# Kernel tuning notes

Measured on AMD Instinct MI355X. Metric: run time of the kernel, lower is better.

## Reference

```python
import math
import jax, jax.numpy as jnp
from jax import lax
import numpy as np

D_MODEL = 1024
BATCH = 2
SEQ = 8192
DEPTH = 4

N_MIXERS = 3
HEAD_DIM = 64
D_FF = 2816
RMS_EPS = 1e-6
BLOCK = 128
NEG_INF = -1e30
FFN_HALF = 0.5

A_GROUPS = ((128, 1), (512, 4), (2048, 16))
A_HEADS = D_MODEL // HEAD_DIM
A_IN = len(A_GROUPS) * 3 * A_HEADS * HEAD_DIM
B_HEADS = D_MODEL // (2 * HEAD_DIM)
B_IN = 3 * D_MODEL
C_HEADS = D_MODEL // HEAD_DIM
C_KV_HEADS = C_HEADS // 8
C_WINDOW = 128
C_IN = (C_HEADS + 2 * C_KV_HEADS) * HEAD_DIM

N_A = (DEPTH + 2) // 3
N_B = (DEPTH + 1) // 3
N_C = DEPTH // 3


def rms_norm(x, g):
    xf = x.astype(jnp.float32)
    y = xf * lax.rsqrt(jnp.mean(xf * xf, axis=-1, keepdims=True) + RMS_EPS)
    return (y * g.astype(jnp.float32)).astype(x.dtype)


def alibi_slopes(n_heads):
    return jnp.asarray(np.array([2.0 ** (-8.0 * (h + 1) / n_heads) for h in range(n_heads)], dtype=np.float32))


def swiglu(x, w_gate, w_up, w_down):
    return (jax.nn.silu(x @ w_gate) * (x @ w_up)) @ w_down


def diff_lambda_init(layer_idx):
    return 0.8 - 0.6 * math.exp(-0.3 * layer_idx)


def banded_attention(q, k, v, slopes, max_dist, sinks=None):
    b, l, hq, dh = q.shape
    hkv = k.shape[2]
    g = hq // hkv
    nb = -(-l // BLOCK)
    pad = nb * BLOCK - l
    padl = lambda t: jnp.pad(t, ((0, 0), (0, pad), (0, 0), (0, 0)))
    qb = padl(q).reshape(b, nb, BLOCK, hkv, g, dh)
    kb = padl(k).reshape(b, nb, BLOCK, hkv, dh)
    vb = padl(v).reshape(b, nb, BLOCK, hkv, dh)

    def with_prev(t):
        prev = jnp.pad(t, ((0, 0), (1, 0), (0, 0), (0, 0), (0, 0)))[:, :nb]
        return jnp.concatenate([prev, t], axis=2)

    kw, vw = with_prev(kb), with_prev(vb)
    scores = jnp.einsum('bnqhgd,bnkhd->bnhgqk', qb, kw).astype(jnp.float32) * (dh ** -0.5)
    kj = jnp.arange(2 * BLOCK)[None, :]
    dist = (jnp.arange(BLOCK)[:, None] + BLOCK) - kj
    key_pos = jnp.arange(nb)[:, None, None] * BLOCK - BLOCK + kj[None]
    valid = (dist >= 0) & (dist <= max_dist) & (key_pos >= 0)
    sl = slopes.astype(jnp.float32).reshape(hkv, g, 1, 1)
    scores = scores - sl * dist.astype(jnp.float32)
    scores = jnp.where(valid[None, :, None, None], scores, NEG_INF)
    m = jnp.max(scores, axis=-1)
    if sinks is not None:
        sink = sinks.astype(jnp.float32).reshape(1, 1, hkv, g, 1)
        m = jnp.maximum(m, sink)
    p = jnp.exp(scores - m[..., None])
    denom = jnp.sum(p, axis=-1)
    if sinks is not None:
        denom = denom + jnp.exp(sink - m)
    o = jnp.einsum('bnhgqk,bnkhd->bnqhgd', p / denom[..., None], vw.astype(jnp.float32))
    lse = m + jnp.log(denom)
    o = o.reshape(b, nb * BLOCK, hq, dh)[:, :l]
    lse = lse.transpose(0, 1, 4, 2, 3).reshape(b, nb * BLOCK, hq)[:, :l]
    return o, lse


def dilated_attention(h, w_in, w_out):
    b, s, _ = h.shape
    proj = (h @ w_in).reshape(b, s, len(A_GROUPS), 3, A_HEADS, HEAD_DIM)
    slopes = alibi_slopes(A_HEADS)
    outs, lses = [], []
    for gi, (window, dil) in enumerate(A_GROUPS):
        def to_classes(t):
            return t.reshape(b, s // dil, dil, A_HEADS, HEAD_DIM).transpose(0, 2, 1, 3, 4).reshape(b * dil, s // dil, A_HEADS, HEAD_DIM)
        q, k, v = (to_classes(proj[:, :, gi, c]) for c in range(3))
        o, lse = banded_attention(q, k, v, slopes * dil, window // dil)
        outs.append(o.reshape(b, dil, s // dil, A_HEADS, HEAD_DIM).transpose(0, 2, 1, 3, 4).reshape(b, s, A_HEADS, HEAD_DIM))
        lses.append(lse.reshape(b, dil, s // dil, A_HEADS).transpose(0, 2, 1, 3).reshape(b, s, A_HEADS))
    wts = jax.nn.softmax(jnp.stack(lses, axis=0), axis=0)
    o = jnp.sum(wts[..., None] * jnp.stack(outs, axis=0), axis=0)
    return o.reshape(b, s, A_HEADS * HEAD_DIM).astype(h.dtype) @ w_out


def diff_attention(h, w_in, w_out, lam, subln_g, lambda_init):
    b, s, _ = h.shape
    proj = h @ w_in
    q = proj[..., :D_MODEL].reshape(b, s, B_HEADS, 2, HEAD_DIM)
    k = proj[..., D_MODEL:2 * D_MODEL].reshape(b, s, B_HEADS, 2, HEAD_DIM)
    v = proj[..., 2 * D_MODEL:].reshape(b, s, B_HEADS, 2 * HEAD_DIM)
    lamf = lam.astype(jnp.float32)
    lam_full = jnp.exp(jnp.sum(lamf[0] * lamf[1])) - jnp.exp(jnp.sum(lamf[2] * lamf[3])) + lambda_init
    slopes = alibi_slopes(B_HEADS)[:, None, None, None]
    nb = s // BLOCK
    qb = q.reshape(b, nb, BLOCK, B_HEADS, 2, HEAD_DIM).transpose(1, 0, 2, 3, 4, 5)
    kpos = jnp.arange(s)
    scale = HEAD_DIM ** -0.5

    def block_fn(args):
        qblk, n = args
        qpos = n * BLOCK + jnp.arange(BLOCK)
        sc = jnp.einsum('bqhcd,bkhcd->bhcqk', qblk, k).astype(jnp.float32) * scale
        dist = qpos[:, None] - kpos[None, :]
        sc = jnp.where(dist >= 0, sc - slopes * dist.astype(jnp.float32), NEG_INF)
        p = jax.nn.softmax(sc, axis=-1)
        a = p[:, :, 0] - lam_full * p[:, :, 1]
        return jnp.einsum('bhqk,bkhe->bqhe', a, v.astype(jnp.float32))

    o = lax.map(block_fn, (qb, jnp.arange(nb)))
    o = o.transpose(1, 0, 2, 3, 4).reshape(b, s, B_HEADS, 2 * HEAD_DIM)
    o = rms_norm(o, subln_g) * (1.0 - lambda_init)
    return o.reshape(b, s, D_MODEL).astype(h.dtype) @ w_out


def swa_sink_attention(h, w_in, b_in, w_out, sinks):
    b, s, _ = h.shape
    proj = h @ w_in + b_in
    nq, nk = C_HEADS * HEAD_DIM, C_KV_HEADS * HEAD_DIM
    q = proj[..., :nq].reshape(b, s, C_HEADS, HEAD_DIM)
    k = proj[..., nq:nq + nk].reshape(b, s, C_KV_HEADS, HEAD_DIM)
    v = proj[..., nq + nk:].reshape(b, s, C_KV_HEADS, HEAD_DIM)
    o, _ = banded_attention(q, k, v, alibi_slopes(C_HEADS), C_WINDOW - 1, sinks)
    return o.reshape(b, s, nq).astype(h.dtype) @ w_out


def setup_inputs(seed: int = 0) -> dict:
    key = jax.random.key(seed)
    ks = jax.random.split(key, 16)
    nrm = lambda k, shape, sc: jax.random.normal(k, shape, jnp.float32) * sc
    return {
        "x": nrm(ks[0], (BATCH, SEQ, D_MODEL), 1.0),
        "norm_pre": 1.0 + nrm(ks[1], (DEPTH, 3, D_MODEL), 0.02),
        "norm_post": 1.0 + nrm(ks[2], (DEPTH, 3, D_MODEL), 0.02),
        "ffn_w_gate": nrm(ks[3], (DEPTH, 2, D_MODEL, D_FF), D_MODEL ** -0.5),
        "ffn_w_up": nrm(ks[4], (DEPTH, 2, D_MODEL, D_FF), D_MODEL ** -0.5),
        "ffn_w_down": nrm(ks[5], (DEPTH, 2, D_FF, D_MODEL), D_FF ** -0.5),
        "a_w_in": nrm(ks[6], (N_A, D_MODEL, A_IN), D_MODEL ** -0.5),
        "a_w_out": nrm(ks[7], (N_A, A_HEADS * HEAD_DIM, D_MODEL), (A_HEADS * HEAD_DIM) ** -0.5),
        "b_w_in": nrm(ks[8], (N_B, D_MODEL, B_IN), D_MODEL ** -0.5),
        "b_w_out": nrm(ks[9], (N_B, D_MODEL, D_MODEL), D_MODEL ** -0.5),
        "b_lambda": nrm(ks[10], (N_B, 4, HEAD_DIM), 0.1),
        "b_subln": 1.0 + nrm(ks[11], (N_B, 2 * HEAD_DIM), 0.02),
        "c_w_in": nrm(ks[12], (N_C, D_MODEL, C_IN), D_MODEL ** -0.5),
        "c_b_in": nrm(ks[13], (N_C, C_IN), 0.02),
        "c_w_out": nrm(ks[14], (N_C, C_HEADS * HEAD_DIM, D_MODEL), (C_HEADS * HEAD_DIM) ** -0.5),
        "c_sinks": nrm(ks[15], (N_C, C_HEADS), 0.5),
    }


def reference(x, norm_pre, norm_post, ffn_w_gate, ffn_w_up, ffn_w_down, a_w_in, a_w_out, b_w_in, b_w_out, b_lambda, b_subln, c_w_in, c_b_in, c_w_out, c_sinks):
    for i in range(DEPTH):
        f = swiglu(rms_norm(x, norm_pre[i, 0]), ffn_w_gate[i, 0], ffn_w_up[i, 0], ffn_w_down[i, 0])
        x = x + FFN_HALF * rms_norm(f, norm_post[i, 0])
        hn = rms_norm(x, norm_pre[i, 1])
        kind, j = i % N_MIXERS, i // N_MIXERS
        if kind == 0:
            m = dilated_attention(hn, a_w_in[j], a_w_out[j])
        elif kind == 1:
            m = diff_attention(hn, b_w_in[j], b_w_out[j], b_lambda[j], b_subln[j], diff_lambda_init(i))
        else:
            m = swa_sink_attention(hn, c_w_in[j], c_b_in[j], c_w_out[j], c_sinks[j])
        x = x + rms_norm(m, norm_post[i, 1])
        f = swiglu(rms_norm(x, norm_pre[i, 2]), ffn_w_gate[i, 1], ffn_w_up[i, 1], ffn_w_down[i, 1])
        x = x + FFN_HALF * rms_norm(f, norm_post[i, 2])
    return x
```

## Files before the change

### kernel.hip

```cpp
#include <hip/hip_runtime.h>
#include <hip/hip_cooperative_groups.h>
#include <cstdio>
#include <cstdint>
#include <cmath>
__device__ __forceinline__ int opaque_tid() { int t = threadIdx.x; asm volatile("" : "+v"(t)); return t; }
namespace pg8 {
#define PG8_LAS __attribute__((address_space(3)))
typedef unsigned short bf16_t;
typedef short bf16x8 __attribute__((ext_vector_type(8)));
typedef float f32x4 __attribute__((ext_vector_type(4)));
typedef unsigned u32x4 __attribute__((ext_vector_type(4)));
constexpr int BM = 256, BK = 64, HALF = 128, HTB = HALF * BK * 2  , STAGE_BYTES = 8 * HTB, NXCD = 8, WGM = 8;

__host__ __device__ __forceinline__ int lds_byte(int r, int c) { const int st = (r >> 4) * 2 + (c >> 5), rr = r & 15, cc = c & 31, ob = rr * 64 + cc * 2; return st * 1024 + (ob ^ (((ob >> 9) & 1) << 5)); }
__host__ __device__ __forceinline__ void stage_rc(int b, int& R, int& C) { const int st = b / 1024, sb = b % 1024, swz = sb ^ (((sb >> 9) & 1) << 5); R = (st >> 1) * 16 + swz / 64; C = (st & 1) * 32 + (swz % 64) / 2; }
__host__ __device__ __forceinline__ int perm32(int rho) { const int n = rho >> 4, i = rho & 15; return 8 * (i >> 2) + 4 * n + (i & 3); }

struct Unit { int pm, pn; };
struct Gemm { const bf16_t* A; const bf16_t* Bt; int M, N, K; };

struct StaticOrder {
    int nM, nN, nwg, G, c;
    __host__ __device__ void init(int M, int N, int G_, int c_) { nM = M / BM; nN = N / BM; nwg = nM * nN; G = G_; c = c_; }
    __host__ __device__ bool next(int i, Unit& u) const {
        const long L = (long)i * G + c; if (L >= nwg) return false;
        int wgid = (int)L; { const int q = nwg / NXCD, r = nwg % NXCD, xcd = wgid % NXCD, off = wgid / NXCD; wgid = (xcd < r ? xcd * (q + 1) : r * (q + 1) + (xcd - r) * q) + off; }
        const int nig = WGM * nN, gid = wgid / nig, fm = gid * WGM, gsz = (nM - fm) < WGM ? (nM - fm) : WGM;
        u.pm = fm + ((wgid % nig) % gsz); u.pn = (wgid % nig) / gsz; return true;
    }
    __device__ __forceinline__ void a_ready(const Unit&) const {}
    __device__ __forceinline__ void done(const Unit&) const {}
};


typedef float f32x2 __attribute__((ext_vector_type(2)));
typedef __bf16 bf16x2_t __attribute__((ext_vector_type(2)));
__device__ __forceinline__ unsigned cvt_pk_bf16(float lo, float hi) { f32x2 v = {lo, hi}; bf16x2_t b = __builtin_convertvector(v, bf16x2_t); return __builtin_bit_cast(unsigned, b); }

struct EpiProj {
    static constexpr bool PERM = true, AFTER_DRAIN = false;
    bf16_t* O; int ldc; const float* bias; float qscale;
    __device__ __forceinline__ void operator()(const f32x4 (&acc)[2][2][4][2], const Unit& u, int wr, int wc, int fr, int fq) const {
        const int row0 = u.pm * BM + wr * 64 + fr; const int colt = u.pn * BM;
        const float sc = (((colt >> 10) % 3) == 0) ? qscale : 1.f;
        const int col0 = colt + wc * 32 + 8 * fq;
        f32x4 bv[2][2];
#pragma unroll
        for (int bj = 0; bj < 2; ++bj)
#pragma unroll
            for (int n = 0; n < 2; ++n) bv[bj][n] = bias ? *(const f32x4*)(bias + col0 + bj * HALF + 4 * n) : (f32x4){0.f, 0.f, 0.f, 0.f};
#pragma unroll
        for (int ai = 0; ai < 2; ++ai)
#pragma unroll
            for (int m = 0; m < 4; ++m) { bf16_t* rowp = O + (size_t)(row0 + ai * HALF + m * 16) * ldc + col0;
#pragma unroll
                for (int bj = 0; bj < 2; ++bj) { f32x4 v0 = (acc[ai][bj][m][0] + bv[bj][0]) * sc, v1 = (acc[ai][bj][m][1] + bv[bj][1]) * sc;
                    u32x4 w; w.x = cvt_pk_bf16(v0[0], v0[1]); w.y = cvt_pk_bf16(v0[2], v0[3]); w.z = cvt_pk_bf16(v1[0], v1[1]); w.w = cvt_pk_bf16(v1[2], v1[3]);
                    *(u32x4*)(rowp + bj * HALF) = w; } }
    }
};

struct EpiSwiGLU {
    static constexpr bool PERM = true, AFTER_DRAIN = false;
    bf16_t* O; int ldc;
    __device__ __forceinline__ void operator()(const f32x4 (&acc)[2][2][4][2], const Unit& u, int wr, int wc, int fr, int fq) const {
        const int row0 = u.pm * BM + wr * 64 + fr; const int col0 = u.pn * HALF + wc * 32 + 8 * fq;
#pragma unroll
        for (int ai = 0; ai < 2; ++ai)
#pragma unroll
            for (int m = 0; m < 4; ++m) { bf16_t* rowp = O + (size_t)(row0 + ai * HALF + m * 16) * ldc + col0;
                float r[8];
#pragma unroll
                for (int n = 0; n < 2; ++n)
#pragma unroll
                    for (int j = 0; j < 4; ++j) { const float g = acc[ai][0][m][n][j], up = acc[ai][1][m][n][j];
                        const float e = __builtin_amdgcn_exp2f(g * -1.4426950408889634f);
                        r[n * 4 + j] = g * __builtin_amdgcn_rcpf(1.f + e) * up; }
                u32x4 w; w.x = cvt_pk_bf16(r[0], r[1]); w.y = cvt_pk_bf16(r[2], r[3]); w.z = cvt_pk_bf16(r[4], r[5]); w.w = cvt_pk_bf16(r[6], r[7]);
                *(u32x4*)rowp = w; }
    }
};

struct EpiF32Stats {
    static constexpr bool PERM = false, AFTER_DRAIN = false;
    float* F; int ldc; float* stats;
    __device__ __forceinline__ void operator()(const f32x4 (&acc)[2][2][4][2], const Unit& u, int wr, int wc, int fr, int fq) const {
        const int row0 = u.pm * BM + wr * 64 + fr; const int col0 = u.pn * BM + wc * 32 + 4 * fq;
#pragma unroll
        for (int ai = 0; ai < 2; ++ai)
#pragma unroll
            for (int m = 0; m < 4; ++m) { const int row = row0 + ai * HALF + m * 16; float* rowp = F + (size_t)row * ldc + col0; float s = 0.f;
#pragma unroll
                for (int bj = 0; bj < 2; ++bj)
#pragma unroll
                    for (int n = 0; n < 2; ++n) { const f32x4 v = acc[ai][bj][m][n]; s += (v[0] * v[0] + v[1] * v[1]) + (v[2] * v[2] + v[3] * v[3]); *(f32x4*)(rowp + bj * HALF + n * 16) = v; }
                s += __shfl_xor(s, 16); s += __shfl_xor(s, 32);
                if (fq == 0) stats[(size_t)row * 16 + u.pn * 4 + wc] = s; }
    }
};
template <class Epi, class Sched, bool ALIGN_EPI = false, bool SP2 = false>
__device__ __forceinline__ void gemm_phase(PG8_LAS unsigned char* lds, const Gemm g, const Sched& S, const Epi& E) {
    const int tid = opaque_tid(), wid = __builtin_amdgcn_readfirstlane(tid >> 6), lane = tid & 63, wr = wid >> 2, wc = wid & 3, fr = lane & 15, fq = lane >> 4;
    const int K = g.K, nt = K / BK;
    unsigned voffA[2], voffB[2];
#pragma unroll
    for (int i = 0; i < 2; ++i) { int R, C; stage_rc(tid * 16 + i * 8192, R, C); const int Rb = Epi::PERM ? ((R & ~31) + perm32(R & 31)) : R;
        voffA[i] = (unsigned)(R * K + C) * 2u; voffB[i] = (unsigned)(Rb * K + C) * 2u; }
    const size_t kstep = (size_t)(BK * 2);
    const size_t hstep = (size_t)HALF * K * 2;
    const size_t tstep = 2 * hstep;
    const unsigned ldsw = (unsigned)wid * 1024u;
    const int aoff = lds_byte(wr * 64 + fr, fq * 8), boff = lds_byte(wc * 32 + fr, fq * 8);
#define PG8_SA(b, h) (((b) * 2 + (h)) * HTB)
#define PG8_SB(b, h) ((4 + (b) * 2 + (h)) * HTB)
#define PG8_STAGE(bufoff, gbase, voff) do { _Pragma("unroll") for (int _i = 0; _i < 2; ++_i) \
        __builtin_amdgcn_global_load_lds((const unsigned*)((const char*)(gbase) + (voff)[_i]), (PG8_LAS unsigned*)(lds + (bufoff) + ldsw + _i * 8192), 16, 0, 0); } while (0)
#define PG8_LDA(dst, b, h) do { _Pragma("unroll") for (int m = 0; m < 4; ++m) _Pragma("unroll") for (int k = 0; k < 2; ++k) dst[m][k] = *(const PG8_LAS bf16x8*)(lds + PG8_SA(b, h) + aoff + m * 2048 + k * 1024); } while (0)
#define PG8_LDB(dst, b, h) do { _Pragma("unroll") for (int n = 0; n < 2; ++n) _Pragma("unroll") for (int k = 0; k < 2; ++k) dst[n][k] = *(const PG8_LAS bf16x8*)(lds + PG8_SB(b, h) + boff + n * 2048 + k * 1024); } while (0)
#define PG8_MMA(ai, bj, At, Bt) do { __builtin_amdgcn_s_setprio(1); _Pragma("unroll") for (int m = 0; m < 4; ++m) _Pragma("unroll") for (int n = 0; n < 2; ++n) _Pragma("unroll") for (int k = 0; k < 2; ++k) \
        acc[ai][bj][m][n] = __builtin_amdgcn_mfma_f32_16x16x32_bf16(Bt[n][k], At[m][k], acc[ai][bj][m][n], 0, 0, 0); __builtin_amdgcn_s_setprio(0); } while (0)
#define PG8_WAIT_V(n) asm volatile("s_waitcnt vmcnt(" #n ")" ::: "memory")
#define PG8_WAIT_L(n) asm volatile("s_waitcnt lgkmcnt(" #n ")" ::: "memory")
#define PG8_BAR __builtin_amdgcn_s_barrier()
#define PG8_SCHED __builtin_amdgcn_sched_barrier(0)
    Unit cur, nxt; int ui = 0;
    if (!S.next(0, cur)) return;
    f32x4 acc[2][2][4][2];
#pragma unroll
    for (int a = 0; a < 2; ++a)
#pragma unroll
        for (int b = 0; b < 2; ++b)
#pragma unroll
            for (int m = 0; m < 4; ++m)
#pragma unroll
                for (int n = 0; n < 2; ++n) acc[a][b][m][n] = (f32x4){0.f, 0.f, 0.f, 0.f};
    bf16x8 At[4][2], B0[2][2], B1[2][2];
    const char* cA = (const char*)g.A + (size_t)cur.pm * tstep; const char* cB = (const char*)g.Bt + (size_t)cur.pn * tstep;
    S.a_ready(cur);
    if constexpr (SP2) {
        PG8_STAGE(PG8_SB(0, 0), cB, voffB); PG8_STAGE(PG8_SB(0, 1), cB + hstep, voffB); PG8_STAGE(PG8_SA(0, 0), cA, voffA); PG8_STAGE(PG8_SA(0, 1), cA + hstep, voffA);
        if (wr == 1) PG8_BAR;
        PG8_WAIT_V(2); PG8_BAR;
        PG8_STAGE(PG8_SB(1, 0), cB + kstep, voffB); PG8_STAGE(PG8_SA(1, 0), cA + kstep, voffA); PG8_STAGE(PG8_SB(1, 1), cB + hstep + kstep, voffB);
        PG8_WAIT_V(6); PG8_BAR;
    } else {
        PG8_STAGE(PG8_SB(0, 0), cB, voffB); PG8_STAGE(PG8_SA(0, 0), cA, voffA); PG8_STAGE(PG8_SB(0, 1), cB + hstep, voffB); PG8_STAGE(PG8_SA(0, 1), cA + hstep, voffA);
        if (wr == 1) PG8_BAR;
        PG8_WAIT_V(4); PG8_BAR;
        PG8_STAGE(PG8_SB(1, 0), cB + kstep, voffB); PG8_STAGE(PG8_SA(1, 0), cA + kstep, voffA); PG8_STAGE(PG8_SB(1, 1), cB + hstep + kstep, voffB);
        PG8_WAIT_V(6); PG8_BAR;
    }
    for (;;) {
        const bool has_next = S.next(ui + 1, nxt);
        const char* nA = has_next ? (const char*)g.A + (size_t)nxt.pm * tstep : cA; const char* nB = has_next ? (const char*)g.Bt + (size_t)nxt.pn * tstep : cB;
        for (int t = 0; t < nt; t += 2) {
            const bool last = (t == nt - 2);
            const char* a1 = cA + (size_t)(t + 1) * kstep;
            const char* a2 = last ? nA : cA + (size_t)(t + 2) * kstep; const char* b2 = last ? nB : cB + (size_t)(t + 2) * kstep;
            const char* a3 = a2 + kstep; const char* b3 = b2 + kstep;
            if (last && has_next) S.a_ready(nxt);
            if constexpr (SP2) {
            PG8_LDB(B0, 0, 0); PG8_LDB(B1, 0, 1); PG8_SCHED; PG8_LDA(At, 0, 0); PG8_STAGE(PG8_SA(1, 1), a1 + hstep, voffA);
            PG8_WAIT_V(8); PG8_WAIT_L(0); PG8_BAR; PG8_MMA(0, 0, At, B0); PG8_MMA(0, 1, At, B1); PG8_BAR; PG8_SCHED;
            PG8_LDA(At, 0, 1); PG8_STAGE(PG8_SB(0, 0), b2, voffB); PG8_STAGE(PG8_SB(0, 1), b2 + hstep, voffB); PG8_STAGE(PG8_SA(0, 0), a2, voffA);
            PG8_WAIT_V(8); PG8_WAIT_L(0); PG8_BAR; PG8_MMA(1, 0, At, B0); PG8_MMA(1, 1, At, B1); PG8_BAR; PG8_SCHED;
            PG8_LDB(B0, 1, 0); PG8_LDB(B1, 1, 1); PG8_SCHED; PG8_LDA(At, 1, 0); PG8_STAGE(PG8_SA(0, 1), a2 + hstep, voffA);
            PG8_WAIT_V(8); PG8_WAIT_L(0); PG8_BAR; PG8_MMA(0, 0, At, B0); PG8_MMA(0, 1, At, B1); PG8_BAR; PG8_SCHED;
            PG8_LDA(At, 1, 1); PG8_STAGE(PG8_SB(1, 0), b3, voffB); PG8_STAGE(PG8_SB(1, 1), b3 + hstep, voffB); PG8_STAGE(PG8_SA(1, 0), a3, voffA);
            PG8_WAIT_V(8); PG8_WAIT_L(0); PG8_BAR; PG8_MMA(1, 0, At, B0); PG8_MMA(1, 1, At, B1); PG8_BAR; PG8_SCHED;
            } else {
            PG8_LDB(B0, 0, 0); PG8_SCHED; PG8_LDA(At, 0, 0); PG8_STAGE(PG8_SA(1, 1), a1 + hstep, voffA);
            PG8_WAIT_L(8); PG8_BAR; PG8_WAIT_L(0); PG8_MMA(0, 0, At, B0); PG8_BAR; PG8_SCHED;
            PG8_LDB(B1, 0, 1); PG8_STAGE(PG8_SB(0, 0), b2, voffB);
            PG8_BAR; PG8_WAIT_L(0); PG8_MMA(0, 1, At, B1); PG8_BAR;
            PG8_LDA(At, 0, 1); PG8_STAGE(PG8_SA(0, 0), a2, voffA);
            PG8_BAR; PG8_WAIT_L(0); PG8_MMA(1, 0, At, B0); PG8_BAR; PG8_SCHED;
            PG8_STAGE(PG8_SB(0, 1), b2 + hstep, voffB);
            PG8_WAIT_V(6); PG8_BAR; PG8_MMA(1, 1, At, B1); PG8_BAR;
            PG8_LDB(B0, 1, 0); PG8_SCHED; PG8_LDA(At, 1, 0); PG8_STAGE(PG8_SA(0, 1), a2 + hstep, voffA);
            PG8_WAIT_L(8); PG8_BAR; PG8_WAIT_L(0); PG8_MMA(0, 0, At, B0); PG8_BAR; PG8_SCHED;
            PG8_LDB(B1, 1, 1); PG8_STAGE(PG8_SB(1, 0), b3, voffB);
            PG8_BAR; PG8_WAIT_L(0); PG8_MMA(0, 1, At, B1); PG8_BAR;
            PG8_LDA(At, 1, 1); PG8_STAGE(PG8_SA(1, 0), a3, voffA);
            PG8_BAR; PG8_WAIT_L(0); PG8_MMA(1, 0, At, B0); PG8_BAR; PG8_SCHED;
            PG8_STAGE(PG8_SB(1, 1), b3 + hstep, voffB);
            PG8_WAIT_V(6); PG8_BAR; PG8_MMA(1, 1, At, B1); PG8_BAR;
            }
        }
        if constexpr (ALIGN_EPI) { if (wr == 0) PG8_BAR; }
        if constexpr (!Epi::AFTER_DRAIN) { E(acc, cur, wr, wc, fr, fq); S.done(cur); }
        if (!has_next) break;
#pragma unroll
        for (int a = 0; a < 2; ++a)
#pragma unroll
            for (int b = 0; b < 2; ++b)
#pragma unroll
                for (int m = 0; m < 4; ++m)
#pragma unroll
                    for (int n = 0; n < 2; ++n) acc[a][b][m][n] = (f32x4){0.f, 0.f, 0.f, 0.f};
        cur = nxt; cA = nA; cB = nB; ++ui;
        if constexpr (ALIGN_EPI) { if (wr == 1) PG8_BAR; }
    }
    PG8_WAIT_V(0);
    if constexpr (!ALIGN_EPI) { if (wr == 0) PG8_BAR; }
    PG8_BAR;
    if constexpr (Epi::AFTER_DRAIN) { E.fused(acc, cur, wr, wc, fr, fq, lds, wid, lane); S.done(cur); }
#undef PG8_SA
#undef PG8_SB
#undef PG8_STAGE
#undef PG8_LDA
#undef PG8_LDB
#undef PG8_MMA
#undef PG8_WAIT_V
#undef PG8_WAIT_L
#undef PG8_BAR
#undef PG8_SCHED
}
}

namespace att {
typedef unsigned short bf16_t;
typedef short bf16x8 __attribute__((ext_vector_type(8)));
typedef short s16x4 __attribute__((ext_vector_type(4)));
typedef float f32x16 __attribute__((ext_vector_type(16)));
typedef float f32x4 __attribute__((ext_vector_type(4)));
typedef unsigned u32x4 __attribute__((ext_vector_type(4)));
typedef unsigned u32x2 __attribute__((ext_vector_type(2)));
#define ATT_LAS __attribute__((address_space(3)))
constexpr int KROWB = 144;
constexpr int VROWB = 136;
constexpr int KBYTES = 64 * KROWB;
template <int DV> struct Geo { static constexpr int VBYTES = DV * VROWB, BUF = KBYTES + VBYTES; };
typedef __bf16 bf16x2_t __attribute__((ext_vector_type(2)));
typedef float f32x2 __attribute__((ext_vector_type(2)));
__device__ __forceinline__ unsigned pk2(float lo, float hi) { f32x2 v = {lo, hi}; bf16x2_t b = __builtin_convertvector(v, bf16x2_t); return __builtin_bit_cast(unsigned, b); }
__device__ __forceinline__ int crow(int r, int hi) { return (r & 3) + 8 * (r >> 2) + 4 * hi; }

template <int DV>
__device__ __forceinline__ void core(ATT_LAS unsigned char* lds, const bf16_t* __restrict__ qp, const bf16_t* __restrict__ kp, const bf16_t* __restrict__ vp, long stride,
                                     int n0, int kt_lo, int kt_hi, int max_dist, float slope2, f32x16 (&o)[DV / 32], float& m, float& l) {
    const int tid = opaque_tid(), lane = tid & 63, l32 = lane & 31, hi = lane >> 5; const int wid = __builtin_amdgcn_readfirstlane(tid >> 6);
    const int wq0 = n0 + wid * 32, qi = wq0 + l32;
    bf16x8 qf[4];
#pragma unroll
    for (int s = 0; s < 4; ++s) qf[s] = *(const bf16x8*)(qp + (long)qi * stride + s * 16 + hi * 8);
#pragma unroll
    for (int d0 = 0; d0 < DV / 32; ++d0)
#pragma unroll
        for (int r = 0; r < 16; ++r) o[d0][r] = 0.f;
    const int kkey = tid >> 3, kch = tid & 7;
    const bf16_t* kg = kp + (long)kkey * stride + kch * 8;
    const bf16_t* vg = vp + (long)lane * stride + wid * 8;
    const long tstep = 64 * stride;
    u32x4 kreg, vreg[DV / 64];
    kreg = *(const u32x4*)(kg + (long)kt_lo * tstep);
#pragma unroll
    for (int j = 0; j < DV / 64; ++j) vreg[j] = *(const u32x4*)(vg + (long)kt_lo * tstep + j * 64);
    int cur = 0;
    for (int kt = kt_lo; kt < kt_hi; ++kt) {
        ATT_LAS unsigned char* Kb = lds + cur * Geo<DV>::BUF; ATT_LAS unsigned char* Vb = Kb + KBYTES;
        *(ATT_LAS u32x4*)(Kb + kkey * KROWB + kch * 16) = kreg;
#pragma unroll
        for (int j = 0; j < DV / 64; ++j) {
            const int dbase = (wid + 8 * j) * 8;
#pragma unroll
            for (int e = 0; e < 4; ++e) {
                const unsigned w = vreg[j][e];
                *(ATT_LAS unsigned short*)(Vb + (dbase + 2 * e) * VROWB + lane * 2) = (unsigned short)(w & 0xffffu);
                *(ATT_LAS unsigned short*)(Vb + (dbase + 2 * e + 1) * VROWB + lane * 2) = (unsigned short)(w >> 16);
            }
        }
        __syncthreads();
        if (kt + 1 < kt_hi) {
            kreg = *(const u32x4*)(kg + (long)(kt + 1) * tstep);
#pragma unroll
            for (int j = 0; j < DV / 64; ++j) vreg[j] = *(const u32x4*)(vg + (long)(kt + 1) * tstep + j * 64);
        }
        const int k0 = kt * 64;
        const bool relevant = (k0 <= wq0 + 31) && (k0 + 63 >= wq0 - max_dist);
        if (relevant) {
            f32x16 s0, s1;
#pragma unroll
            for (int r = 0; r < 16; ++r) { s0[r] = 0.f; s1[r] = 0.f; }
#pragma unroll
            for (int s = 0; s < 4; ++s) {
                const bf16x8 ka = *(const ATT_LAS bf16x8*)(Kb + l32 * KROWB + s * 32 + hi * 16);
                const bf16x8 kb = *(const ATT_LAS bf16x8*)(Kb + (32 + l32) * KROWB + s * 32 + hi * 16);
                s0 = __builtin_amdgcn_mfma_f32_32x32x16_bf16(ka, qf[s], s0, 0, 0, 0);
                s1 = __builtin_amdgcn_mfma_f32_32x32x16_bf16(kb, qf[s], s1, 0, 0, 0);
            }
            const int rel0 = k0 + 4 * hi - qi;
            const float relf = (float)rel0;
#pragma unroll
            for (int r = 0; r < 16; ++r) {
                const float c = (float)((r & 3) + 8 * (r >> 2));
                s0[r] = s0[r] + slope2 * (relf + c);
                s1[r] = s1[r] + slope2 * (relf + c + 32.f);
            }
            const bool need_mask = (k0 + 63 > wq0) || (k0 < wq0 + 31 - max_dist);
            if (need_mask) {
#pragma unroll
                for (int r = 0; r < 16; ++r) {
                    const int rel = rel0 + (r & 3) + 8 * (r >> 2);
                    if (rel > 0 || rel < -max_dist) s0[r] = -INFINITY;
                    if (rel + 32 > 0 || rel + 32 < -max_dist) s1[r] = -INFINITY;
                }
            }
            float mx = fmaxf(s0[0], s1[0]);
#pragma unroll
            for (int r = 1; r < 16; ++r) mx = fmaxf(mx, fmaxf(s0[r], s1[r]));
            mx = fmaxf(mx, __shfl_xor(mx, 32));
            const float mnew = fmaxf(m, mx);
            const float alpha = __builtin_amdgcn_exp2f(m - mnew);
            m = mnew;
            float ps = 0.f;
#pragma unroll
            for (int r = 0; r < 16; ++r) { s0[r] = __builtin_amdgcn_exp2f(s0[r] - mnew); s1[r] = __builtin_amdgcn_exp2f(s1[r] - mnew); ps += s0[r] + s1[r]; }
            l = l * alpha + ps;
#pragma unroll
            for (int d0 = 0; d0 < DV / 32; ++d0)
#pragma unroll
                for (int r = 0; r < 16; ++r) o[d0][r] *= alpha;
            u32x4 pw[4];
#pragma unroll
            for (int e = 0; e < 4; ++e) {
                pw[0][e] = pk2(s0[2 * e], s0[2 * e + 1]); pw[1][e] = pk2(s0[8 + 2 * e], s0[8 + 2 * e + 1]);
                pw[2][e] = pk2(s1[2 * e], s1[2 * e + 1]); pw[3][e] = pk2(s1[8 + 2 * e], s1[8 + 2 * e + 1]);
            }
#pragma unroll
            for (int ks = 0; ks < 4; ++ks) {
                const bf16x8 pf = __builtin_bit_cast(bf16x8, pw[ks]);
#pragma unroll
                for (int d0 = 0; d0 < DV / 32; ++d0) {
                    const ATT_LAS unsigned char* vr = Vb + (d0 * 32 + l32) * VROWB + (ks * 16 + 4 * hi) * 2;
                    const s16x4 lo = *(const ATT_LAS s16x4*)(vr), hh = *(const ATT_LAS s16x4*)(vr + 16);
                    const bf16x8 vf = (bf16x8){lo[0], lo[1], lo[2], lo[3], hh[0], hh[1], hh[2], hh[3]};
                    o[d0] = __builtin_amdgcn_mfma_f32_32x32x16_bf16(vf, pf, o[d0], 0, 0, 0);
                }
            }
        }
        cur ^= 1;
    }
    __syncthreads();
}
}

namespace cg = cooperative_groups;
typedef unsigned short bf16;
typedef float f32x4 __attribute__((ext_vector_type(4)));
typedef unsigned v4u __attribute__((ext_vector_type(4)));
typedef unsigned v2u __attribute__((ext_vector_type(2)));
#define LAS __attribute__((address_space(3)))
constexpr int NWAVES = 8;
constexpr int BATCH = 2, SEQ = 8192, D = 1024, DFF = 2816, M = BATCH * SEQ, DEPTH = 4;
constexpr float RMS_EPS = 1e-6f, LOG2E = 1.4426950408889634f, QSCALE = 0.125f * LOG2E;
constexpr size_t MiB = 1u << 20;
constexpr size_t WS_W = 0, WS_BIG = 185 * MiB, WS_H = 281 * MiB, WS_F = 313 * MiB, WS_O = 377 * MiB, WS_STATS = 409 * MiB, WS_LSE = 410 * MiB, WS_END = 411 * MiB;
constexpr size_t W_GU = (size_t)2 * DFF * D, W_DN = (size_t)D * DFF, W_FFN = W_GU + W_DN;
constexpr size_t WO_AIN = 8 * W_FFN, W_AIN = (size_t)9216 * D, WO_AOUT = WO_AIN + 2 * W_AIN, W_SQ = (size_t)D * D;
constexpr size_t WO_BIN = WO_AOUT + 2 * W_SQ, W_BIN = (size_t)3072 * D, WO_BOUT = WO_BIN + W_BIN, WO_CIN = WO_BOUT + W_SQ, W_CIN = (size_t)1280 * D, WO_COUT = WO_CIN + W_CIN, WO_END = WO_COUT + W_SQ;
static_assert(WO_END * 2 <= WS_BIG, "weights fit");
constexpr int LDS_BYTES = 131072 + 1024;

__device__ __forceinline__ float wave_sum(float v) {
#pragma unroll
    for (int o = 1; o < 64; o <<= 1) v += __shfl_xor(v, o);
    return v;
}
__device__ __forceinline__ unsigned pk2(float lo, float hi) { return att::pk2(lo, hi); }

__device__ __forceinline__ void transpose_item(const float* __restrict__ W, int K, int N, bf16* WT, LAS float* scr, int item, int lane, int mode) {
    const int nblk = N / 32, kb = item / nblk, nb = item % nblk, k0 = 64 * kb, n0 = 32 * nb;
    int drow0 = n0;
    if (mode) drow0 = 256 * (n0 >> 7) + (n0 & 127) + (mode == 2 ? 128 : 0);
#pragma unroll 8
    for (int i = 0; i < 32; ++i) { const int kk = 2 * i + (lane >> 5); scr[kk * 33 + (lane & 31)] = W[(size_t)(k0 + kk) * N + n0 + (lane & 31)]; }
    asm volatile("s_waitcnt lgkmcnt(0)" ::: "memory");
    const int c = lane & 7;
#pragma unroll
    for (int j = 0; j < 4; ++j) { const int n = (lane >> 3) + 8 * j; const LAS float* s = scr + (8 * c) * 33 + n;
        v4u o; o.x = pk2(s[0 * 33], s[1 * 33]); o.y = pk2(s[2 * 33], s[3 * 33]); o.z = pk2(s[4 * 33], s[5 * 33]); o.w = pk2(s[6 * 33], s[7 * 33]);
        *(v4u*)(WT + (size_t)(drow0 + n) * K + k0 + 8 * c) = o; }
    asm volatile("s_waitcnt lgkmcnt(0)" ::: "memory");
}

struct Args {
    const float* x; const float* norm_pre; const float* norm_post; const float* wg; const float* wu; const float* wd;
    const float* a_in; const float* a_out; const float* b_in; const float* b_out; const float* b_lambda; const float* b_subln;
    const float* c_in; const float* c_bin; const float* c_out; const float* c_sinks;
    float* out; unsigned char* ws;
};

__device__ __forceinline__ void rowpass(const float* F, const float* stats, const float* xin, float* xout, const float* gpost, float coef, const float* gpre, bf16* hout, int gw, int NGW, int lane) {
    for (int m = gw; m < M; m += NGW) {
        const f32x4* fr = (const f32x4*)(F + (size_t)m * D) + lane; const f32x4* xr = (const f32x4*)(xin + (size_t)m * D) + lane;
        float st = (lane < 16) ? stats[(size_t)m * 16 + lane] : 0.f;
        f32x4 f[4], x[4];
#pragma unroll
        for (int j = 0; j < 4; ++j) { f[j] = fr[64 * j]; x[j] = xr[64 * j]; }
        const float rstd = coef * __builtin_amdgcn_rsqf(wave_sum(st) * (1.f / D) + RMS_EPS);
        float s2 = 0.f;
#pragma unroll
        for (int j = 0; j < 4; ++j) { const f32x4 g = *((const f32x4*)gpost + lane + 64 * j); x[j] = x[j] + f[j] * g * rstd; s2 += (x[j].x * x[j].x + x[j].y * x[j].y) + (x[j].z * x[j].z + x[j].w * x[j].w);
            *((f32x4*)(xout + (size_t)m * D) + lane + 64 * j) = x[j]; }
        if (gpre) {
            const float r2 = __builtin_amdgcn_rsqf(wave_sum(s2) * (1.f / D) + RMS_EPS);
            v2u* o8 = (v2u*)(hout + (size_t)m * D) + lane;
#pragma unroll
            for (int j = 0; j < 4; ++j) { const f32x4 g = *((const f32x4*)gpre + lane + 64 * j); const f32x4 y = x[j] * g * r2; v2u w; w.x = pk2(y.x, y.y); w.y = pk2(y.z, y.w); o8[64 * j] = w; }
        }
    }
}

__device__ __forceinline__ float alibi_slope(int h, int nheads) { return exp2f(-8.0f * (float)(h + 1) / (float)nheads); }

__device__ __forceinline__ void prologue_phase(const Args& a, LAS unsigned char* lds, int gw, int NGW, int wave, int lane) {
    bf16* Wt = (bf16*)(a.ws + WS_W); bf16* Hb = (bf16*)(a.ws + WS_H);
    LAS float* scr = (LAS float*)(lds + wave * 16384);
    constexpr int I_FFN = 1408, N_FFN = 24 * I_FFN, I_AIN = 16 * 288, I_SQ = 512, I_BIN = 16 * 96, I_CIN = 16 * 40;
    constexpr int NITEMS = N_FFN + 2 * I_AIN + 2 * I_SQ + I_BIN + I_SQ + I_CIN + I_SQ;
    for (int it = gw; it < NITEMS; it += NGW) {
        int r = it; const float* src; bf16* dst; int K = D, N = D, mode = 0;
        if (r < N_FFN) { const int mi = r / I_FFN, f = mi / 3, kind = mi % 3; r -= mi * I_FFN;
            if (kind == 0) { src = a.wg + (size_t)f * D * DFF; dst = Wt + f * W_FFN; N = DFF; mode = 1; }
            else if (kind == 1) { src = a.wu + (size_t)f * D * DFF; dst = Wt + f * W_FFN; N = DFF; mode = 2; }
            else { src = a.wd + (size_t)f * DFF * D; dst = Wt + f * W_FFN + W_GU; K = DFF; }
        } else { r -= N_FFN;
            if (r < 2 * I_AIN) { const int j = r / I_AIN; r -= j * I_AIN; src = a.a_in + (size_t)j * D * 9216; dst = Wt + WO_AIN + j * W_AIN; N = 9216; }
            else { r -= 2 * I_AIN;
                if (r < 2 * I_SQ) { const int j = r / I_SQ; r -= j * I_SQ; src = a.a_out + (size_t)j * D * D; dst = Wt + WO_AOUT + j * W_SQ; }
                else { r -= 2 * I_SQ;
                    if (r < I_BIN) { src = a.b_in; dst = Wt + WO_BIN; N = 3072; }
                    else { r -= I_BIN;
                        if (r < I_SQ) { src = a.b_out; dst = Wt + WO_BOUT; }
                        else { r -= I_SQ;
                            if (r < I_CIN) { src = a.c_in; dst = Wt + WO_CIN; N = 1280; }
                            else { r -= I_CIN; src = a.c_out; dst = Wt + WO_COUT; } } } } } }
        transpose_item(src, K, N, dst, scr, r, lane, mode);
    }
    for (int m = gw; m < M; m += NGW) {
        const f32x4* xr = (const f32x4*)(a.x + (size_t)m * D) + lane; f32x4 x[4]; float s2 = 0.f;
#pragma unroll
        for (int j = 0; j < 4; ++j) { x[j] = xr[64 * j]; s2 += (x[j].x * x[j].x + x[j].y * x[j].y) + (x[j].z * x[j].z + x[j].w * x[j].w); }
        const float r2 = __builtin_amdgcn_rsqf(wave_sum(s2) * (1.f / D) + RMS_EPS);
        v2u* o8 = (v2u*)(Hb + (size_t)m * D) + lane;
#pragma unroll
        for (int j = 0; j < 4; ++j) { const f32x4 g = *((const f32x4*)a.norm_pre + lane + 64 * j); const f32x4 y = x[j] * g * r2; v2u w; w.x = pk2(y.x, y.y); w.y = pk2(y.z, y.w); o8[64 * j] = w; }
    }
}

__device__ __forceinline__ void attn_a_phase(const Args& a, LAS unsigned char* lds, int gi, int bid, int G, int wave, int lane) {
    const bf16* BIG = (const bf16*)(a.ws + WS_BIG); float* Fb = (float*)(a.ws + WS_F); bf16* Ob = (bf16*)(a.ws + WS_O); float* lse_run = (float*)(a.ws + WS_LSE);
    const int dil = (gi == 0) ? 1 : (gi == 1) ? 4 : 16; const int nsub = SEQ / dil, nqb = nsub / 256;
    for (int u = bid; u < 1024; u += G) {
        const int qb = u % nqb; int t = u / nqb; const int cls = t % dil; t /= dil; const int h = t & 15, b = t >> 4;
        const bf16* base = BIG + ((size_t)b * SEQ + cls) * 3072 + h * 64;
        const int n0 = qb * 256; const int kt_lo = (n0 >= 128) ? (n0 / 64 - 2) : 0, kt_hi = n0 / 64 + 4;
        const float slope2 = alibi_slope(h, 16) * (float)dil * LOG2E;
        att::f32x16 o[2]; float mrun = -1e30f, lrun = 0.f;
        att::core<64>(lds, base, base + 1024, base + 2048, (long)dil * 3072, n0, kt_lo, kt_hi, 128, slope2, o, mrun, lrun);
        const int l32 = lane & 31, hi = lane >> 5;
        lrun += __shfl_xor(lrun, 32);
        const float inv = 1.f / lrun; float lse = mrun + __log2f(lrun);
        const size_t tok = (size_t)b * SEQ + (size_t)(n0 + wave * 32 + l32) * dil + cls;
        float w_old = 0.f, w_new = 1.f;
        if (gi > 0) { const float lo = lse_run[tok * 16 + h]; const float mm = fmaxf(lo, lse); const float e0 = __builtin_amdgcn_exp2f(lo - mm), e1 = __builtin_amdgcn_exp2f(lse - mm);
            const float rs = 1.f / (e0 + e1); w_old = e0 * rs; w_new = e1 * rs; lse = mm + __log2f(e0 + e1); }
        if (gi < 2 && hi == 0) lse_run[tok * 16 + h] = lse;
        w_new *= inv;
#pragma unroll
        for (int d0 = 0; d0 < 2; ++d0)
#pragma unroll
            for (int gq = 0; gq < 4; ++gq) {
                const int d = d0 * 32 + 8 * gq + 4 * hi;
                f32x4 v = {o[d0][4 * gq] * w_new, o[d0][4 * gq + 1] * w_new, o[d0][4 * gq + 2] * w_new, o[d0][4 * gq + 3] * w_new};
                float* fp = Fb + tok * D + h * 64 + d;
                if (gi > 0) { const f32x4 old = *(const f32x4*)fp; v = v + old * w_old; }
                if (gi < 2) *(f32x4*)fp = v;
                else { v2u w; w.x = pk2(v.x, v.y); w.y = pk2(v.z, v.w); *(v2u*)(Ob + tok * D + h * 64 + d) = w; }
            }
    }
}

__device__ __forceinline__ void attn_b_phase(const Args& a, LAS unsigned char* lds, int layer, int bid, int G, int wave, int lane) {
    const bf16* BIG = (const bf16*)(a.ws + WS_BIG); float* Fb = (float*)(a.ws + WS_F); bf16* Ob = (bf16*)(a.ws + WS_O);
    const int jm = layer / 3;
    const float lambda_init = 0.8f - 0.6f * expf(-0.3f * (float)layer);
    const float* lam = a.b_lambda + (size_t)jm * 256;
    const float d1 = wave_sum(lam[lane] * lam[64 + lane]), d2 = wave_sum(lam[128 + lane] * lam[192 + lane]);
    const float lam_full = expf(d1) - expf(d2) + lambda_init;
    const float* subln = a.b_subln + (size_t)jm * 128;
    const int l32 = lane & 31, hi = lane >> 5;
    for (int u2 = bid; u2 < 1024; u2 += G) {
        const int u = u2 & 255, ps = u2 >> 8; const int c = ps & 1;
        const int s = u & 15, h = (u >> 4) & 7, b = u >> 7;
        const int qb = (ps >> 1) ? 31 - s : s; const int n0 = qb * 256;
        const size_t tok = (size_t)b * SEQ + n0 + wave * 32 + l32;
        const int hh = 2 * h + c;
        const bf16* base = BIG + (size_t)b * SEQ * 3072;
        const float slope2 = alibi_slope(h, 8) * LOG2E;
        att::f32x16 o[4]; float mrun = -1e30f, lrun = 0.f;
        att::core<128>(lds, base + hh * 64, base + 1024 + hh * 64, base + 2048 + h * 128, 3072L, n0, 0, n0 / 64 + 4, 1 << 30, slope2, o, mrun, lrun);
        lrun += __shfl_xor(lrun, 32);
        const float inv = 1.f / lrun;
        if (c == 0) {
#pragma unroll
            for (int d0 = 0; d0 < 4; ++d0)
#pragma unroll
                for (int gq = 0; gq < 4; ++gq) { const int d = d0 * 32 + 8 * gq + 4 * hi;
                    *(f32x4*)(Fb + tok * D + h * 128 + d) = (f32x4){o[d0][4 * gq] * inv, o[d0][4 * gq + 1] * inv, o[d0][4 * gq + 2] * inv, o[d0][4 * gq + 3] * inv}; }
        } else {
            const float sc2 = -lam_full * inv; float ss = 0.f;
#pragma unroll
            for (int d0 = 0; d0 < 4; ++d0)
#pragma unroll
                for (int gq = 0; gq < 4; ++gq) { const int d = d0 * 32 + 8 * gq + 4 * hi; const f32x4 o1 = *(const f32x4*)(Fb + tok * D + h * 128 + d);
#pragma unroll
                    for (int j = 0; j < 4; ++j) { const float df = o1[j] + sc2 * o[d0][4 * gq + j]; o[d0][4 * gq + j] = df; ss += df * df; } }
            ss += __shfl_xor(ss, 32);
            const float rs = __builtin_amdgcn_rsqf(ss * (1.f / 128.f) + RMS_EPS) * (1.f - lambda_init);
#pragma unroll
            for (int d0 = 0; d0 < 4; ++d0)
#pragma unroll
                for (int gq = 0; gq < 4; ++gq) { const int d = d0 * 32 + 8 * gq + 4 * hi; const f32x4 gs = *(const f32x4*)(subln + d);
                    v2u w; w.x = pk2(o[d0][4 * gq] * rs * gs.x, o[d0][4 * gq + 1] * rs * gs.y); w.y = pk2(o[d0][4 * gq + 2] * rs * gs.z, o[d0][4 * gq + 3] * rs * gs.w);
                    *(v2u*)(Ob + tok * D + h * 128 + d) = w; }
        }
    }
}

__device__ __forceinline__ void attn_c_phase(const Args& a, LAS unsigned char* lds, int jm, int bid, int G, int wave, int lane) {
    const bf16* BIG = (const bf16*)(a.ws + WS_BIG); bf16* Ob = (bf16*)(a.ws + WS_O);
    for (int u = bid; u < 1024; u += G) {
        const int qb = u & 31, h = (u >> 5) & 15, b = u >> 9; const int kvh = h >> 3;
        const bf16* base = BIG + (size_t)b * SEQ * 1280;
        const int n0 = qb * 256; const int kt_lo = (n0 >= 128) ? (n0 / 64 - 2) : 0, kt_hi = n0 / 64 + 4;
        const float slope2 = alibi_slope(h, 16) * LOG2E;
        const int l32 = lane & 31, hi = lane >> 5;
        att::f32x16 o[2]; float mrun = a.c_sinks[jm * 16 + h] * LOG2E, lrun = (hi == 0) ? 1.f : 0.f;
        att::core<64>(lds, base + h * 64, base + 1024 + kvh * 64, base + 1152 + kvh * 64, 1280L, n0, kt_lo, kt_hi, 127, slope2, o, mrun, lrun);
        lrun += __shfl_xor(lrun, 32);
        const float inv = 1.f / lrun;
        const size_t tok = (size_t)b * SEQ + n0 + wave * 32 + l32;
#pragma unroll
        for (int d0 = 0; d0 < 2; ++d0)
#pragma unroll
            for (int gq = 0; gq < 4; ++gq) { const int d = d0 * 32 + 8 * gq + 4 * hi;
                v2u w; w.x = pk2(o[d0][4 * gq] * inv, o[d0][4 * gq + 1] * inv); w.y = pk2(o[d0][4 * gq + 2] * inv, o[d0][4 * gq + 3] * inv);
                *(v2u*)(Ob + tok * D + h * 64 + d) = w; }
    }
}

constexpr int STEPS = 14;
__global__ void __launch_bounds__(NWAVES * 64, 2) mega_fwd(Args a) {
    extern __shared__ __attribute__((aligned(16))) unsigned char lds_raw[];
    LAS unsigned char* lds = (LAS unsigned char*)lds_raw;
    cg::grid_group grid = cg::this_grid();
    prologue_phase(a, lds, blockIdx.x * NWAVES + __builtin_amdgcn_readfirstlane(threadIdx.x >> 6), gridDim.x * NWAVES, __builtin_amdgcn_readfirstlane(threadIdx.x >> 6), threadIdx.x & 63);
    grid.sync();
#pragma unroll 1
    for (int ph = 0; ph < DEPTH * STEPS; ++ph) {
        const int layer = ph / STEPS, st = ph % STEPS; const int kind = layer % 3, jm = layer / 3;
        if (kind != 0 && st >= 5 && st <= 8) continue;
        const int G = gridDim.x, bid = blockIdx.x; const int tid_ = opaque_tid(); const int lane = tid_ & 63; const int wave = __builtin_amdgcn_readfirstlane(tid_ >> 6);
        unsigned char* ws = a.ws;
        bf16* Wt = (bf16*)(ws + WS_W);
        if (st == 0 || st == 11) {
            const int f = layer * 2 + (st == 11);
            pg8::Gemm g{(const bf16*)(ws + WS_H), Wt + f * W_FFN, M, 2 * DFF, D}; pg8::StaticOrder S; S.init(M, 2 * DFF, G, bid);
            pg8::EpiSwiGLU E{(bf16*)(ws + WS_BIG), DFF};
            pg8::gemm_phase<pg8::EpiSwiGLU, pg8::StaticOrder, true, true>(lds, g, S, E);
        } else if (st == 1 || st == 12 || st == 9) {
            pg8::Gemm g; g.M = M; g.N = D;
            if (st == 9) { g.A = (const bf16*)(ws + WS_O); g.K = D; g.Bt = (kind == 0) ? Wt + WO_AOUT + jm * W_SQ : (kind == 1) ? Wt + WO_BOUT : Wt + WO_COUT; }
            else { const int f = layer * 2 + (st == 12); g.A = (const bf16*)(ws + WS_BIG); g.K = DFF; g.Bt = Wt + f * W_FFN + W_GU; }
            pg8::StaticOrder S; S.init(M, D, G, bid);
            pg8::EpiF32Stats E{(float*)(ws + WS_F), D, (float*)(ws + WS_STATS)};
            pg8::gemm_phase<pg8::EpiF32Stats, pg8::StaticOrder, true, true>(lds, g, S, E);
        } else if (st == 3 || st == 5 || st == 7) {
            pg8::Gemm g; g.A = (const bf16*)(ws + WS_H); g.M = M; g.K = D; const float* bias = nullptr;
            if (kind == 0) { g.N = 3072; g.Bt = Wt + WO_AIN + jm * W_AIN + (size_t)((st - 3) >> 1) * 3072 * D; }
            else if (kind == 1) { g.N = 3072; g.Bt = Wt + WO_BIN; }
            else { g.N = 1280; g.Bt = Wt + WO_CIN; bias = a.c_bin + (size_t)jm * 1280; }
            pg8::StaticOrder S; S.init(M, g.N, G, bid);
            pg8::EpiProj E{(bf16*)(ws + WS_BIG), g.N, bias, QSCALE};
            pg8::gemm_phase<pg8::EpiProj, pg8::StaticOrder, true, true>(lds, g, S, E);
        } else if (st == 4 || st == 6 || st == 8) {
            if (kind == 0) attn_a_phase(a, lds, (st - 4) >> 1, bid, G, wave, lane);
            else if (kind == 1) attn_b_phase(a, lds, layer, bid, G, wave, lane);
            else attn_c_phase(a, lds, jm, bid, G, wave, lane);
        } else {
            const int gw = bid * NWAVES + wave, NGW = G * NWAVES;
            const int pi = (st == 2) ? 0 : (st == 10) ? 1 : 2;
            const float* gpre = (pi < 2) ? a.norm_pre + (size_t)(layer * 3 + pi + 1) * D : (layer + 1 < DEPTH ? a.norm_pre + (size_t)((layer + 1) * 3) * D : nullptr);
            const float* xin = (ph == 2) ? a.x : a.out;
            rowpass((const float*)(ws + WS_F), (const float*)(ws + WS_STATS), xin, a.out, a.norm_post + (size_t)(layer * 3 + pi) * D, (pi == 1) ? 1.0f : 0.5f, gpre, (bf16*)(ws + WS_H), gw, NGW, lane);
        }
        if (ph != DEPTH * STEPS - 1) grid.sync();
    }
}

extern "C" void kernel_launch(void* const* d_in, const int* in_sizes, int n_in, void* d_out, int out_size, void* d_ws, size_t ws_size, hipStream_t stream) {
    static int grid_blocks = 0;
    if (grid_blocks == 0) {
        if (n_in != 16 || in_sizes[0] != M * D || out_size != M * D || ws_size < WS_END) { fprintf(stderr, "kernel_launch: unexpected shapes / workspace (%d inputs, ws %zu)\n", n_in, ws_size); grid_blocks = -1; return; }
        int dev = 0, cus = 0, per_cu = 0;
        hipGetDevice(&dev);
        hipDeviceGetAttribute(&cus, hipDeviceAttributeMultiprocessorCount, dev);
        if (hipFuncSetAttribute((const void*)mega_fwd, hipFuncAttributeMaxDynamicSharedMemorySize, LDS_BYTES) != hipSuccess) { fprintf(stderr, "hipFuncSetAttribute failed\n"); grid_blocks = -1; return; }
        if (hipOccupancyMaxActiveBlocksPerMultiprocessor(&per_cu, (const void*)mega_fwd, NWAVES * 64, LDS_BYTES) != hipSuccess || per_cu < 1) { fprintf(stderr, "occupancy query failed (%d)\n", per_cu); per_cu = 1; }
        (void)hipGetLastError();
        grid_blocks = cus * per_cu;
    }
    if (grid_blocks < 0) return;
    Args a{};
    a.x = (const float*)d_in[0]; a.norm_pre = (const float*)d_in[1]; a.norm_post = (const float*)d_in[2]; a.wg = (const float*)d_in[3]; a.wu = (const float*)d_in[4]; a.wd = (const float*)d_in[5];
    a.a_in = (const float*)d_in[6]; a.a_out = (const float*)d_in[7]; a.b_in = (const float*)d_in[8]; a.b_out = (const float*)d_in[9]; a.b_lambda = (const float*)d_in[10]; a.b_subln = (const float*)d_in[11];
    a.c_in = (const float*)d_in[12]; a.c_bin = (const float*)d_in[13]; a.c_out = (const float*)d_in[14]; a.c_sinks = (const float*)d_in[15];
    a.out = (float*)d_out; a.ws = (unsigned char*)d_ws;
    void* args[] = {&a};
    hipError_t e = hipLaunchCooperativeKernel((const void*)mega_fwd, dim3(grid_blocks), dim3(NWAVES * 64), args, LDS_BYTES, stream);
    if (e != hipSuccess) fprintf(stderr, "cooperative launch failed: %s (grid %d)\n", hipGetErrorString(e), grid_blocks);
}
```

Before: 5.884 ms.

## Replace cooperative grid.sync with hierarchical per-XCD atomic barrier

Result: faster. 5.012 ms (-14.8%).

```diff
diff --git a/kernel.hip b/kernel.hip
--- a/kernel.hip
+++ b/kernel.hip
@@ -355,12 +355,80 @@
 constexpr int BATCH = 2, SEQ = 8192, D = 1024, DFF = 2816, M = BATCH * SEQ, DEPTH = 4;
 constexpr float RMS_EPS = 1e-6f, LOG2E = 1.4426950408889634f, QSCALE = 0.125f * LOG2E;
 constexpr size_t MiB = 1u << 20;
-constexpr size_t WS_W = 0, WS_BIG = 185 * MiB, WS_H = 281 * MiB, WS_F = 313 * MiB, WS_O = 377 * MiB, WS_STATS = 409 * MiB, WS_LSE = 410 * MiB, WS_END = 411 * MiB;
+constexpr size_t WS_W = 0, WS_BIG = 185 * MiB, WS_H = 281 * MiB, WS_F = 313 * MiB, WS_O = 377 * MiB, WS_STATS = 409 * MiB, WS_LSE = 410 * MiB, WS_BAR = 411 * MiB, WS_END = 412 * MiB;
 constexpr size_t W_GU = (size_t)2 * DFF * D, W_DN = (size_t)D * DFF, W_FFN = W_GU + W_DN;
 constexpr size_t WO_AIN = 8 * W_FFN, W_AIN = (size_t)9216 * D, WO_AOUT = WO_AIN + 2 * W_AIN, W_SQ = (size_t)D * D;
 constexpr size_t WO_BIN = WO_AOUT + 2 * W_SQ, W_BIN = (size_t)3072 * D, WO_BOUT = WO_BIN + W_BIN, WO_CIN = WO_BOUT + W_SQ, W_CIN = (size_t)1280 * D, WO_COUT = WO_CIN + W_CIN, WO_END = WO_COUT + W_SQ;
 static_assert(WO_END * 2 <= WS_BIG, "weights fit");
-constexpr int LDS_BYTES = 131072 + 1024;
+constexpr int LDS_BYTES = 131072 + 1024, MISC_OFF = 131072;
+#define XB_TMO      128
+#define XB_XCNT(j)  (256  + 64 * (j))
+#define XB_XSUB(j)  (1280 + 64 * (j))
+#define XB_XGEN(j)  (2304 + 64 * (j))
+#define XB_TOP      3328
+#define XB_TOPGEN   3392
+#define XCD_BAR_WORDS 3456
+#define XB_SPIN_CAP (1u << 18)
+
+__device__ __forceinline__ unsigned xb_ld(unsigned* p)              { return __hip_atomic_load(p, __ATOMIC_RELAXED, __HIP_MEMORY_SCOPE_AGENT); }
+__device__ __forceinline__ unsigned xb_add(unsigned* p, unsigned v) { return __hip_atomic_fetch_add(p, v, __ATOMIC_RELAXED, __HIP_MEMORY_SCOPE_AGENT); }
+__device__ __forceinline__ unsigned xb_xcc_id() { return (unsigned)__builtin_amdgcn_s_getreg((3 << 11) | 20) & 0xFu; }
+#define XB_SPIN(cond, bar) do { unsigned _sp = 0; while (cond) { __builtin_amdgcn_s_sleep(1); \
+    if ((++_sp & 255u) == 0u) { if (xb_ld(&(bar)[XB_TMO])) break; if (_sp > XB_SPIN_CAP) { atomicAdd(&(bar)[XB_TMO], 1u); break; } } } } while (0)
+
+struct XcdBarrier {
+    unsigned* bar; unsigned x;
+    volatile LAS unsigned* st;
+};
+
+__device__ __forceinline__ XcdBarrier xcd_barrier_post(unsigned* bar, volatile LAS unsigned* st) {
+    XcdBarrier b; b.bar = bar; b.x = xb_xcc_id(); b.st = st;
+    if (threadIdx.x == 0) (void)xb_add(&bar[XB_XCNT(b.x)], 1u);
+    return b;
+}
+__device__ __forceinline__ void xcd_barrier_complete(unsigned* bar, unsigned x, unsigned& nloc, unsigned& nx) {
+    const unsigned G = gridDim.x * gridDim.y * gridDim.z;
+    unsigned sum, cnt, mine, sp = 0u;
+    for (;;) {
+        sum = 0u; cnt = 0u; mine = 0u;
+#pragma unroll
+        for (unsigned j = 0; j < 16; ++j) { const unsigned c = xb_ld(&bar[XB_XCNT(j)]); sum += c; cnt += (c > 0u) ? 1u : 0u; mine = (j == x) ? c : mine; }
+        if (sum == G) break;
+        __builtin_amdgcn_s_sleep(1);
+        if ((++sp & 255u) == 0u) { if (xb_ld(&bar[XB_TMO])) break; if (sp > XB_SPIN_CAP) { atomicAdd(&bar[XB_TMO], 1u); break; } }
+    }
+    nloc = mine > 0u ? mine : 1u; nx = cnt > 0u ? cnt : 1u;
+}
+
+__device__ __forceinline__ void xcd_barrier(const XcdBarrier& b) {
+    asm volatile("s_waitcnt vmcnt(0)" ::: "memory");
+    __syncthreads();
+    if (threadIdx.x == 0) {
+        unsigned* bar = b.bar;
+        __builtin_amdgcn_s_waitcnt(0);
+        unsigned nloc = b.st[0], nx = b.st[1];
+        if (nloc == 0u) { xcd_barrier_complete(bar, b.x, nloc, nx); b.st[0] = nloc; b.st[1] = nx; }
+        const unsigned old = xb_add(&bar[XB_XSUB(b.x)], 1u);
+        const unsigned gen = old / nloc;
+        if (old + 1u == (gen + 1u) * nloc) {
+            __builtin_amdgcn_fence(__ATOMIC_RELEASE, "agent");
+            asm volatile("s_waitcnt vmcnt(0)" ::: "memory");
+            const unsigned og = xb_add(&bar[XB_TOP], 1u);
+            const unsigned tg = og / nx;
+            if (og + 1u == (tg + 1u) * nx) xb_add(&bar[XB_TOPGEN], 1u);
+            else XB_SPIN(xb_ld(&bar[XB_TOPGEN]) == tg, bar);
+            __builtin_amdgcn_fence(__ATOMIC_ACQUIRE, "agent");
+            xb_add(&bar[XB_XGEN(b.x)], 1u);
+            asm volatile("s_waitcnt vmcnt(0)" ::: "memory");
+        } else {
+            XB_SPIN(xb_ld(&bar[XB_XGEN(b.x)]) == gen, bar);
+            __builtin_amdgcn_fence(__ATOMIC_ACQUIRE, "agent");
+            asm volatile("s_waitcnt vmcnt(0)" ::: "memory");
+        }
+    }
+    __syncthreads();
+}
+
 
 __device__ __forceinline__ float wave_sum(float v) {
 #pragma unroll
@@ -556,8 +624,12 @@
     extern __shared__ __attribute__((aligned(16))) unsigned char lds_raw[];
     LAS unsigned char* lds = (LAS unsigned char*)lds_raw;
     cg::grid_group grid = cg::this_grid();
+    unsigned* barw = (unsigned*)(a.ws + WS_BAR);
+    if (blockIdx.x == 0) for (int i = threadIdx.x; i < XCD_BAR_WORDS; i += NWAVES * 64) __hip_atomic_store(barw + i, 0u, __ATOMIC_RELAXED, __HIP_MEMORY_SCOPE_AGENT);
+    if (threadIdx.x < 32) ((volatile LAS unsigned*)(lds + MISC_OFF))[threadIdx.x] = 0u;
     prologue_phase(a, lds, blockIdx.x * NWAVES + __builtin_amdgcn_readfirstlane(threadIdx.x >> 6), gridDim.x * NWAVES, __builtin_amdgcn_readfirstlane(threadIdx.x >> 6), threadIdx.x & 63);
     grid.sync();
+    const XcdBarrier bar = xcd_barrier_post(barw, (volatile LAS unsigned*)(lds + MISC_OFF) + 8);
 #pragma unroll 1
     for (int ph = 0; ph < DEPTH * STEPS; ++ph) {
         const int layer = ph / STEPS, st = ph % STEPS; const int kind = layer % 3, jm = layer / 3;
@@ -596,7 +668,7 @@
             const float* xin = (ph == 2) ? a.x : a.out;
             rowpass((const float*)(ws + WS_F), (const float*)(ws + WS_STATS), xin, a.out, a.norm_post + (size_t)(layer * 3 + pi) * D, (pi == 1) ? 1.0f : 0.5f, gpre, (bf16*)(ws + WS_H), gw, NGW, lane);
         }
-        if (ph != DEPTH * STEPS - 1) grid.sync();
+        if (ph != DEPTH * STEPS - 1) xcd_barrier(bar);
     }
 }
 
```
